# Performance work log

Hardware: AMD Instinct MI355X
Metric: run time of the kernel (lower is better)

## Reference

```python
"""Hybrid interleaved decoder trunk: 2 post-norm (DeepNorm) layers alternating
forgetting attention (FoX) and a causal multi-scale pooling mixer, each branch
widened Mamba-style with a SiLU gate path, with 16 Hymba-style meta tokens
prepended before the first layer and dropped at the end.

Inputs:
  x            (BATCH, SEQ, D_MODEL) float32
  meta_tokens  (N_META, D_MODEL)
  fox_w_in     (D_MODEL, 4*ATTN_WIDTH + N_HEADS)  columns: q | k | v | gate z | forget logits
  fox_b_f      (N_HEADS,)
  fox_w_out    (ATTN_WIDTH, D_MODEL)
  ln0_g, ln0_b (D_MODEL,)
  pool_w_in    (D_MODEL, 2*POOL_WIDTH)            columns: u | gate z
  pool_w_grp   (N_POOL_GROUPS, POOL_GROUP, POOL_GROUP)
  pool_scale   (POOL_WIDTH,)
  pool_w_out   (POOL_WIDTH, D_MODEL)
  ln1_g, ln1_b (D_MODEL,)
Output: (BATCH, SEQ, D_MODEL)
"""
import jax, jax.numpy as jnp
from jax import lax

D_MODEL = 2048
BATCH = 4
SEQ = 4096
DEPTH = 2

N_META = 16
N_MIXERS = 2
N_HEADS = 16
HEAD_DIM = D_MODEL // N_HEADS
ATTN_WIDTH = N_HEADS * HEAD_DIM
FOX_IN_COLS = 4 * ATTN_WIDTH + N_HEADS
Q_BLOCK = 128
POOL_WINDOWS = (2, 4, 8, 16)
N_POOL_GROUPS = len(POOL_WINDOWS)
POOL_WIDTH = D_MODEL
POOL_GROUP = POOL_WIDTH // N_POOL_GROUPS
POOL_IN_COLS = 2 * POOL_WIDTH
ALPHA = (2.0 * DEPTH) ** 0.25
BETA = (8.0 * DEPTH) ** -0.25
LN_EPS = 1e-5


def layer_norm(x, g, b):
    xf = x.astype(jnp.float32)
    mu = jnp.mean(xf, axis=-1, keepdims=True)
    var = jnp.mean(jnp.square(xf - mu), axis=-1, keepdims=True)
    y = (xf - mu) * lax.rsqrt(var + LN_EPS)
    return (y * g.astype(jnp.float32) + b.astype(jnp.float32)).astype(x.dtype)


def _fox_attend(q_blk, c_q, q_pos, k, v, c_k, k_pos):
    s = jnp.einsum('bhqd,bhkd->bhqk', q_blk, k).astype(jnp.float32) * (HEAD_DIM ** -0.5)
    s = s + c_q[..., :, None] - c_k[..., None, :]
    mask = k_pos[None, :] <= q_pos[:, None]
    s = jnp.where(mask[None, None], s, -jnp.inf)
    p = jax.nn.softmax(s, axis=-1)
    return jnp.einsum('bhqk,bhkd->bhqd', p.astype(v.dtype), v)


def fox_mixer(h, w_in, b_f, w_out):
    B, L, _ = h.shape
    proj = h @ w_in
    q, k, v, z, f = jnp.split(proj, [ATTN_WIDTH, 2 * ATTN_WIDTH, 3 * ATTN_WIDTH, 4 * ATTN_WIDTH], axis=-1)
    to_heads = lambda t: t.reshape(B, L, N_HEADS, HEAD_DIM).transpose(0, 2, 1, 3)
    q, k, v = to_heads(q), to_heads(k), to_heads(v)
    log_f = jax.nn.log_sigmoid(f.astype(jnp.float32) + b_f.astype(jnp.float32))
    c = jnp.cumsum(log_f, axis=1).transpose(0, 2, 1)
    k_pos = jnp.arange(L)
    o_meta = _fox_attend(q[:, :, :N_META], c[:, :, :N_META], k_pos[:N_META],
                         k[:, :, :N_META], v[:, :, :N_META], c[:, :, :N_META], k_pos[:N_META])
    n_blk = (L - N_META) // Q_BLOCK
    q_r = q[:, :, N_META:].reshape(B, N_HEADS, n_blk, Q_BLOCK, HEAD_DIM).transpose(2, 0, 1, 3, 4)
    c_r = c[:, :, N_META:].reshape(B, N_HEADS, n_blk, Q_BLOCK).transpose(2, 0, 1, 3)

    def block(args):
        q_blk, c_blk, idx = args
        q_pos = N_META + idx * Q_BLOCK + jnp.arange(Q_BLOCK)
        return _fox_attend(q_blk, c_blk, q_pos, k, v, c, k_pos)

    o_r = lax.map(block, (q_r, c_r, jnp.arange(n_blk)))
    o_r = o_r.transpose(1, 2, 0, 3, 4).reshape(B, N_HEADS, n_blk * Q_BLOCK, HEAD_DIM)
    o = jnp.concatenate([o_meta, o_r], axis=2).transpose(0, 2, 1, 3).reshape(B, L, ATTN_WIDTH)
    return (o * jax.nn.silu(z)) @ w_out


def pool_mixer(h, w_in, w_grp, scale, w_out):
    B, L, _ = h.shape
    proj = h @ w_in
    u, z = jnp.split(proj, [POOL_WIDTH], axis=-1)
    uf = u.astype(jnp.float32).reshape(B, L, N_POOL_GROUPS, POOL_GROUP)
    t1 = jnp.arange(1, L + 1, dtype=jnp.float32)
    outs = []
    for g, w in enumerate(POOL_WINDOWS):
        ug = uf[:, :, g]
        cs = jnp.pad(jnp.cumsum(ug, axis=1), ((0, 0), (w, 0), (0, 0)))
        win_sum = cs[:, w:] - cs[:, :L]
        cnt = jnp.minimum(t1, float(w))[None, :, None]
        outs.append(win_sum / cnt - ug)
    d = jnp.stack(outs, axis=2)
    d = jnp.einsum('blgc,gce->blge', d, w_grp.astype(jnp.float32)).reshape(B, L, POOL_WIDTH)
    d = (d * scale.astype(jnp.float32)).astype(z.dtype)
    return (d * jax.nn.silu(z)) @ w_out


def setup_inputs(seed: int = 0) -> dict:
    key = jax.random.key(seed)
    ks = jax.random.split(key, 14)
    n = jax.random.normal
    f32 = jnp.float32
    return {
        "x": n(ks[0], (BATCH, SEQ, D_MODEL), f32),
        "meta_tokens": n(ks[1], (N_META, D_MODEL), f32),
        "fox_w_in": n(ks[2], (D_MODEL, FOX_IN_COLS), f32) * D_MODEL ** -0.5,
        "fox_b_f": 2.0 + 0.5 * n(ks[3], (N_HEADS,), f32),
        "fox_w_out": n(ks[4], (ATTN_WIDTH, D_MODEL), f32) * ATTN_WIDTH ** -0.5 * BETA,
        "ln0_g": 1.0 + 0.02 * n(ks[5], (D_MODEL,), f32),
        "ln0_b": 0.02 * n(ks[6], (D_MODEL,), f32),
        "pool_w_in": n(ks[7], (D_MODEL, POOL_IN_COLS), f32) * D_MODEL ** -0.5,
        "pool_w_grp": n(ks[8], (N_POOL_GROUPS, POOL_GROUP, POOL_GROUP), f32) * POOL_GROUP ** -0.5,
        "pool_scale": 1.0 + 0.1 * n(ks[9], (POOL_WIDTH,), f32),
        "pool_w_out": n(ks[10], (POOL_WIDTH, D_MODEL), f32) * POOL_WIDTH ** -0.5 * BETA,
        "ln1_g": 1.0 + 0.02 * n(ks[11], (D_MODEL,), f32),
        "ln1_b": 0.02 * n(ks[12], (D_MODEL,), f32),
    }


def reference(x, meta_tokens, fox_w_in, fox_b_f, fox_w_out, ln0_g, ln0_b,
              pool_w_in, pool_w_grp, pool_scale, pool_w_out, ln1_g, ln1_b):
    B = x.shape[0]
    meta = jnp.broadcast_to(meta_tokens[None].astype(x.dtype), (B, N_META, D_MODEL))
    h = jnp.concatenate([meta, x], axis=1)
    norms = ((ln0_g, ln0_b), (ln1_g, ln1_b))
    for i in range(DEPTH):
        if i % N_MIXERS == 0:
            y = fox_mixer(h, fox_w_in, fox_b_f, fox_w_out)
        else:
            y = pool_mixer(h, pool_w_in, pool_w_grp, pool_scale, pool_w_out)
        g, b = norms[i]
        h = layer_norm(ALPHA * h + y, g, b)
    return h[:, N_META:]
```

## Files before the change

kernel.hip:

```cpp
#include <hip/hip_runtime.h>
#include <hip/hip_cooperative_groups.h>
#include <cstdio>
#include <cstdint>
namespace cg = cooperative_groups;

#ifndef MK_N_LAUNCHES
#define MK_N_LAUNCHES 1
#endif

#ifndef PROBE_DUP
#define PROBE_DUP -1
#endif
#define LAS __attribute__((address_space(3)))
typedef unsigned short bf16_t;
typedef short bf16x8 __attribute__((ext_vector_type(8)));
typedef short s16x4 __attribute__((ext_vector_type(4)));
typedef float f32x4 __attribute__((ext_vector_type(4)));
typedef float f32x2 __attribute__((ext_vector_type(2)));
typedef float f32x16 __attribute__((ext_vector_type(16)));
typedef unsigned u32x4 __attribute__((ext_vector_type(4)));
typedef unsigned u32x2 __attribute__((ext_vector_type(2)));

constexpr int DM = 2048, NB = 4, SEQ = 4096, NMETA = 16, NH = 16, HD = 128;
constexpr int M = NB * SEQ;
// ... 1 lines not shown
constexpr int SKV = SEQ + 64;
constexpr int N1 = 8192, N1F = 8208;
constexpr float ALPHA = 1.4142135623730951f;
constexpr float LN_EPS = 1e-5f;
constexpr float ATT_SCALE = 0.08838834764831845f;

constexpr size_t MiB = 1u << 20;
constexpr size_t WS_LOGF = 1 * MiB;
constexpr size_t WS_MB = 3 * MiB;
constexpr size_t WS_PM = 3 * MiB + 256 * 1024;
constexpr size_t WS_GM = 4 * MiB;
constexpr size_t WS_T0M = 4 * MiB + 64 * 1024;
constexpr size_t WS_H1MB = 4 * MiB + 192 * 1024;
constexpr size_t WS_UM = 4 * MiB + 256 * 1024;
constexpr size_t WS_STATS = 5 * MiB;
constexpr size_t WS_W1T = 8 * MiB;
constexpr size_t WS_WOT = 41 * MiB;
constexpr size_t WS_WPT = 49 * MiB;
constexpr size_t WS_WGT = 65 * MiB;
constexpr size_t WS_WO2T = 67 * MiB;
constexpr size_t WS_H0B = 76 * MiB;
constexpr size_t WS_Q = 140 * MiB;
constexpr size_t WS_K = 204 * MiB;
constexpr size_t WS_V = 269 * MiB;
constexpr size_t WS_Z = 334 * MiB;
constexpr size_t WS_END = 398 * MiB;

constexpr int LDS_BYTES = 135168;

__device__ __forceinline__ unsigned cvt_pk_bf16(float lo, float hi) { unsigned r; asm volatile("v_cvt_pk_bf16_f32 %0, %1, %2" : "=v"(r) : "v"(lo), "v"(hi)); return r; }
// ... 222 lines not shown
#pragma unroll
                    for (int n = 0; n < 2; ++n) { const f32x4 tv = *(const f32x4*)(T + off + bj * HALF + n * 16);
                        const f32x4 h1 = (tv - st.x) * st.y * gv[bj][n] + bv[bj][n];
                        *(f32x4*)(T + off + bj * HALF + n * 16) = h1 * ALPHA + acc[ai][bj][m][n]; }
            }
    }
};
}

namespace att {
constexpr int D = 128, NW = 8, QBLK = 32, KVBLK = 64, QB = 256;
constexpr int SHM_V = KVBLK * D * 2, SHM_K = KVBLK * D * 2;
constexpr int OFF_WS = 2 * SHM_V + 2 * SHM_K;
constexpr int OFF_NBK = OFF_WS + NW * 64 * 4;
constexpr int OFF_SCAN = OFF_NBK + SKV * 4;
constexpr int ATT_LDS = OFF_SCAN + 64;
constexpr float SCALE = ATT_SCALE;
constexpr float THR = 8.f;
#define KSWZ(row, colB) ((row) * 256 + ((colB) ^ (((row) & 7) << 4)))
#define SBAR() __builtin_amdgcn_sched_barrier(0)
__device__ __forceinline__ int v_st(int k, int c) { const int kk = (k & ~0xC) | ((k & 4) << 1) | ((k & 8) >> 1); return ((kk >> 3) * 4 + (c >> 5)) * 512 + ((kk & 7) * 32 + (c & 31)) * 2; }
__device__ __forceinline__ int v_rd_base(int lane) { return ((lane & 3) << 3) | (((lane >> 2) & 3) << 6) | (((lane >> 4) & 1) << 5) | (((lane >> 5) & 1) << 8); }
constexpr int v_rd_off(int d0, int ks, int half) { return d0 * 512 + ks * 4096 + half * 2048; }
__device__ __forceinline__ int crow(int r, int hi) { return (r & 3) + 8 * (r >> 2) + 4 * hi; }
__device__ __forceinline__ bf16x8 load8(const bf16_t* p) { return *reinterpret_cast<const bf16x8*>(p); }
__device__ __forceinline__ void mask_tile(f32x16& p0, f32x16& p1, int dq) {
    const float NEG = -__builtin_inff();
#pragma unroll
    for (int r = 0; r < 16; ++r) {
        const int c = (r & 3) + 8 * (r >> 2);
        if (dq - c < 0) p0[r] = NEG;
// ... 78 lines not shown
#define VMWN(n) asm volatile("s_waitcnt vmcnt(%0)" :: "i"(n) : "memory")
#define SLOAD_H(Kp, k0) do { S.st_v0 = load8o((Kp) + VDELTA, ROWB(k0, 0)); S.st_v1 = load8o((Kp) + VDELTA, ROWB(k0, 32));              \
                         S.st_k0 = load8o(Kp, ROWB(k0, 0)); S.st_k1 = load8o(Kp, ROWB(k0, 32)); } while (0)
#define SWRITE_HK(bf) do { *(bf16x8*)(K_lds + (bf) * SHM_K + kws) = S.st_k0; *(bf16x8*)(K_lds + (bf) * SHM_K + kws + 32 * 256) = S.st_k1; } while (0)
#define SWRITE_HV(bf) do { *(bf16x8*)(V_lds + (bf) * SHM_V + vst0) = S.st_v0; *(bf16x8*)(V_lds + (bf) * SHM_V + vst1) = S.st_v1; } while (0)
#define SWRITE_H(bf) do { SWRITE_HV(bf); SWRITE_HK(bf); } while (0)
__device__ __forceinline__ void prime(const BlockRef& cur, char* lds, Seam& S) {
    const int tid = threadIdx.x, wid = __builtin_amdgcn_readfirstlane(tid >> 6), lane = tid & 63, r32 = lane & 31, hi = lane >> 5;
    const int sr = tid >> 4, sc = (tid & 15) * 8, kws = KSWZ(sr, sc * 2); char* K_lds = lds + 2 * SHM_V;
    const unsigned rowoff = (unsigned)(sr * D + sc) * 2u, qoff = (unsigned)((wid * QBLK + r32) * D + hi * 8) * 2u;
#pragma unroll
    for (int d0 = 0; d0 < 8; ++d0) S.qr[d0] = load8o(cur.Q, qoff + d0 * 32);
    SLOAD_H(cur.K, 0); VMW(); SWRITE_HK(0);
    __syncthreads();
}
__device__ __forceinline__ void block(const BlockRef& cur, const BlockRef& nxt, char* lds, Seam& S, const bf16_t* __restrict__ Zg, bf16_t* __restrict__ G) {
    const int tid = threadIdx.x, wid = __builtin_amdgcn_readfirstlane(tid >> 6), lane = tid & 63, r32 = lane & 31, hi = lane >> 5;
    const int NT = (cur.P0 + QB - 1) / KVBLK + 1;
    const int qlo = cur.P0 + wid * QBLK, qm = qlo + r32 - 4 * hi;
    char* V_lds = lds; char* K_lds = lds + 2 * SHM_V;
    float* ws = (float*)(lds + OFF_WS) + wid * 64; float* li_l = ws; float* al_l = ws + 32;
    const float* nbk = (const float*)(lds + OFF_NBK);
    float m_reg = -1e30f, l_reg = 0; f32x16 o[4] = {};
    const int sr = tid >> 4, sc = (tid & 15) * 8, vst0 = v_st(sr, sc), vst1 = v_st(32 + sr, sc), kws = KSWZ(sr, sc * 2);
    const int vb0 = (int)(uintptr_t)V_lds + v_rd_base(lane);
    const bf16_t* Kh = cur.K;
    const unsigned rowoff = (unsigned)(sr * D + sc) * 2u, qoff = (unsigned)((wid * QBLK + r32) * D + hi * 8) * 2u;
#define RESC(a) do { if (__any((a) < 1.f)) { if (hi == 0) al_l[r32] = (a); asm volatile("s_waitcnt lgkmcnt(0)" ::: "memory");              \
                     _Pragma("unroll") for (int d_ = 0; d_ < 4; ++d_) _Pragma("unroll") for (int r = 0; r < 16; ++r) o[d_][r] *= al_l[crow(r, hi)]; } } while (0)
#define KBASE(t) ((t) * KVBLK)
#define MASKT(P0_, P1_, t) do { const int kb_ = KBASE(t); if (kb_ + KVBLK - 1 > qlo) mask_tile(P0_, P1_, qm - kb_); } while (0)
#define SEAM_K0() do { VMWN(8); SWRITE_HK(0); SBAR(); } while (0)
    f32x16 pA0, pA1, pB0, pB1; float mnA, mnB, alA, alB; bf16x8 pa0, pa1, pa2, pa3;
    SWRITE_HV(0); SBAR();
    if (NT > 1) SLOAD_H(Kh, KBASE(1));
    SBAR(); qkt<0>(pA0, pA1, K_lds, nbk, r32, hi, S.qr);
    MASKT(pA0, pA1, 0); partialSM(pA0, pA1, m_reg, mnA, alA);
    if (NT > 1) { VMW(); SWRITE_H(1); }
    __syncthreads();
#define HALF_STEP(PX0, PX1, mnX, alX, PY0, PY1, alY, t, KB, VB, SB) do {                                                      \
        SBAR(); qkt<KB>(PX0, PX1, K_lds, nbk + (t) * KVBLK, r32, hi, S.qr);                                                   \
        finishSM(PY0, PY1, alY, l_reg, pa0, pa1, pa2, pa3); SBAR();                                                           \
        if ((t) + 1 < NT) { SLOAD_H(Kh, KBASE((t) + 1)); SBAR(); }                                                        \
        pv_tile<VB>(o, vb0, pa0, pa1, pa2, pa3); MASKT(PX0, PX1, (t)); partialSM(PX0, PX1, m_reg, mnX, alX);                  \
        __syncthreads();                                                                                                      \
        if ((t) + 1 < NT) { VMW(); SWRITE_H(SB); }                                                                            \
        RESC(alX); __syncthreads(); } while (0)
    for (int t = 1; t + 1 < NT; t += 2) {
        HALF_STEP(pB0, pB1, mnB, alB, pA0, pA1, alA, t, 1, 0, 0);
        HALF_STEP(pA0, pA1, mnA, alA, pB0, pB1, alB, t + 1, 0, 1, 1);
    }
    SLOAD_H(nxt.K, 0); SBAR();
#pragma unroll
    for (int d0 = 0; d0 < 8; ++d0) S.qr[d0] = load8o(nxt.Q, qoff + d0 * 32);
    SBAR();
    finishSM(pA0, pA1, alA, l_reg, pa0, pa1, pa2, pa3); SBAR();
    pv_tile<0>(o, vb0, pa0, pa1, pa2, pa3);
    SBAR(); SEAM_K0();
    if (hi == 0) li_l[r32] = l_reg; asm volatile("s_waitcnt lgkmcnt(0)" ::: "memory");
    {
        float* stgA = (float*)(lds + (wid < 4 ? SHM_V + wid * 4096 : 2 * SHM_V + SHM_K + (wid - 4) * 4096));
        float* stgB = (float*)(lds + ATT_LDS + wid * 4096);
        const bf16_t* zp = Zg + (size_t)(cur.row0 + wid * QBLK) * DM + cur.h * HD + (size_t)(lane >> 4) * DM + (lane & 15) * 8;
// ... 12 lines not shown
            for (int rr = 0; rr < 8; ++rr) { const int r = 8 * p + rr; float* dst = ((rr >> 2) ? stgB : stgA) + ((rr & 3) + 4 * hi) * 128 + r32;
#pragma unroll
                for (int d0 = 0; d0 < 4; ++d0) dst[d0 * 32] = o[d0][r] * rli[r]; }
            asm volatile("s_waitcnt lgkmcnt(0)" ::: "memory");
#pragma unroll
            for (int k = 0; k < 4; ++k) { const float* src = ((k >> 1) ? stgB : stgA) + (((k & 1) * 4 + (lane >> 4)) * 128 + (lane & 15) * 8);
                const f32x4 a0 = *(const f32x4*)src, a1 = *(const f32x4*)(src + 4); const u32x4 zw = zv[p][k];
                u32x4 w;
                w.x = cvt_pk_bf16(a0[0] * silu_f(bflo(zw.x)), a0[1] * silu_f(bfhi(zw.x))); w.y = cvt_pk_bf16(a0[2] * silu_f(bflo(zw.y)), a0[3] * silu_f(bfhi(zw.y)));
                w.z = cvt_pk_bf16(a1[0] * silu_f(bflo(zw.z)), a1[1] * silu_f(bfhi(zw.z))); w.w = cvt_pk_bf16(a1[2] * silu_f(bflo(zw.w)), a1[3] * silu_f(bfhi(zw.w)));
                *(u32x4*)(gp + (size_t)(16 * p + 4 * k) * DM) = w; }
            asm volatile("s_waitcnt lgkmcnt(0)" ::: "memory");
        }
    }
    __syncthreads();
#undef RESC
#undef KBASE
#undef MASKT
#undef SEAM_K0
#undef HALF_STEP
}
#undef ROWB
#undef VMWN
#undef SLOAD_H
#undef SWRITE_HK
#undef SWRITE_HV
#undef SWRITE_H

__device__ __forceinline__ void load_nbk(const float* __restrict__ lf, char* lds) {
    float* nbk = (float*)(lds + OFF_NBK); float* scr = (float*)(lds + OFF_SCAN);
// ... 4 lines not shown
    float incl = s;
#pragma unroll
    for (int off = 1; off < 64; off <<= 1) { const float t = __shfl_up(incl, off); if (lane >= off) incl += t; }
    if (lane == 63) scr[wid] = incl;
    __syncthreads();
    float wp = 0.f;
#pragma unroll
    for (int w = 0; w < 8; ++w) if (w < wid) wp += scr[w];
    float c = wp + incl - s;
    constexpr float INV = 1.0f / SCALE;
#pragma unroll
    for (int j = 0; j < 9; ++j) { c += v[j]; const int p = base + j; if (p < LTOT) { const int kk = p < NMETA ? p : p + 48; nbk[kk] = -c * INV; } }
    if (tid < 48) nbk[16 + tid] = -1e30f;
    __syncthreads();
}
struct Item { int bh, qb0, qb1; };
__device__ __forceinline__ Item decode(int L) { Item it; const int xcd = L & 7, k = L >> 3; it.bh = (k >> 3) * 8 + xcd; const int x = k & 7; it.qb0 = x; it.qb1 = 15 - x; return it; }
__device__ __forceinline__ BlockRef mkref(const Item& it, int pass, const bf16_t* Q, const bf16_t* K) {
    const int qb = pass ? it.qb1 : it.qb0; BlockRef r;
    r.Q = Q + ((size_t)it.bh * SEQ + (size_t)qb * QB) * D; r.K = K + (size_t)it.bh * SKV * D;
    r.P0 = 64 + qb * QB; r.row0 = (it.bh >> 4) * SEQ + qb * QB; r.h = it.bh & 15; return r;
}
__device__ __forceinline__ void attn_phase(char* lds, const bf16_t* Q, const bf16_t* K, const bf16_t* V, const bf16_t* Zg, bf16_t* G, const float* logf) {
    const int total = 512, stride = gridDim.x;
    int L = blockIdx.x; if (L >= total) return;
    Item it = decode(L); int pass = 0;
    BlockRef cur = mkref(it, 0, Q, K);
    load_nbk(logf + (size_t)it.bh * LTOT, lds);
    Seam S;
    prime(cur, lds, S);
    for (;;) {
        const bool more_pass = pass == 0, more_item = L + stride < total, last = !more_pass && !more_item;
        Item itn = it; int passn = pass + 1, Ln = L;
        if (!more_pass) { passn = 0; Ln = more_item ? L + stride : L; itn = decode(Ln); }
        const BlockRef nxt = last ? cur : mkref(itn, passn, Q, K);
        block(cur, nxt, lds, S, Zg, G);
        if (last) break;
        if (itn.bh != it.bh) load_nbk(logf + (size_t)itn.bh * LTOT, lds);
        cur = nxt; it = itn; pass = passn; L = Ln;
    }
}
#undef VMW
#undef SBAR
#undef KSWZ
}

__device__ __forceinline__ f32x4 wave_gemm16(const bf16_t* __restrict__ A, int lda, const bf16_t* __restrict__ Bt, int ldb, int K, int lane) {
    const int fr = lane & 15, fq = lane >> 4;
    const bf16_t* ap = A + (size_t)fr * lda + fq * 8; const bf16_t* bp = Bt + (size_t)fr * ldb + fq * 8;
    f32x4 acc = {0.f, 0.f, 0.f, 0.f};
#pragma unroll 8
    for (int k0 = 0; k0 < K; k0 += 32) {
        const bf16x8 a = *(const bf16x8*)(ap + k0), b = *(const bf16x8*)(bp + k0);
        acc = __builtin_amdgcn_mfma_f32_16x16x32_bf16(a, b, acc, 0, 0, 0);
// ... 55 lines not shown
            asm volatile("s_waitcnt vmcnt(0)" ::: "memory");
        } else {
            XB_SPIN(xb_ld(&bar[XB_XGEN(b.x)]) == gen, bar);
            __builtin_amdgcn_fence(__ATOMIC_ACQUIRE, "agent");
            asm volatile("s_waitcnt vmcnt(0)" ::: "memory");
        }
    }
    __syncthreads();
}

struct Args {
    const float* x; const float* meta; const float* w_in; const float* b_f; const float* w_out; const float* ln0_g; const float* ln0_b;
    const float* pw_in; const float* pw_grp; const float* p_scale; const float* pw_out; const float* ln1_g; const float* ln1_b;
    float* out; unsigned char* ws; int ph_lo, ph_hi;
};
constexpr int N_PHASES = 10;

__device__ __forceinline__ void p0_transpose_item(const float* __restrict__ W, int K, int ldw, int nblk, bf16_t* __restrict__ WT, LAS float* scr, int item, int lane) {
    const int kb = item / nblk, nb = item % nblk, k0 = 64 * kb, n0 = 32 * nb;
#pragma unroll 8
    for (int i = 0; i < 32; ++i) { const int kk = 2 * i + (lane >> 5); scr[kk * 33 + (lane & 31)] = W[(size_t)(k0 + kk) * ldw + n0 + (lane & 31)]; }
    LDS_WAIT(); asm volatile("" ::: "memory");
    const int c = lane & 7;
#pragma unroll
    for (int j = 0; j < 4; ++j) { const int n = (lane >> 3) + 8 * j; const LAS float* s = scr + (8 * c) * 33 + n;
        u32x4 o; o.x = cvt_pk_bf16(s[0 * 33], s[1 * 33]); o.y = cvt_pk_bf16(s[2 * 33], s[3 * 33]); o.z = cvt_pk_bf16(s[4 * 33], s[5 * 33]); o.w = cvt_pk_bf16(s[6 * 33], s[7 * 33]);
        *(u32x4*)(WT + (size_t)(n0 + n) * K + k0 + 8 * c) = o; }
    LDS_WAIT(); asm volatile("" ::: "memory");
}
__device__ __forceinline__ void row_to_bf16(const float* __restrict__ xrow, bf16_t* __restrict__ orow, int lane) {
    const f32x4* xr = (const f32x4*)xrow + lane; u32x2* o8 = (u32x2*)orow + lane;
// ... 17 lines not shown
    for (int j = 0; j < 8; ++j) {
        const f32x4 gv = ((const f32x4*)g)[lane + 64 * j], bv = ((const f32x4*)bb)[lane + 64 * j];
        const f32x4 y = (v[j] - mean) * rstd * gv + bv;
        if (of) ((f32x4*)of)[lane + 64 * j] = y;
        if (ob) { u32x2 w; w.x = cvt_pk_bf16(y[0], y[1]); w.y = cvt_pk_bf16(y[2], y[3]); ((u32x2*)ob)[lane + 64 * j] = w; }
    }
}

__global__ void __launch_bounds__(512, 2) fwd(Args a) {
    extern __shared__ __attribute__((aligned(16))) unsigned char lds[];
    const int tid = threadIdx.x, lane = tid & 63, wid = __builtin_amdgcn_readfirstlane(tid >> 6);
    const int G = gridDim.x, bx = blockIdx.x;
    const int gw = bx * 8 + wid, NGW = G * 8;
    unsigned char* ws = a.ws;
    float* LOGF = (float*)(ws + WS_LOGF); bf16_t* MB = (bf16_t*)(ws + WS_MB); float* PM = (float*)(ws + WS_PM); bf16_t* GM = (bf16_t*)(ws + WS_GM);
    float* T0M = (float*)(ws + WS_T0M); bf16_t* H1MB = (bf16_t*)(ws + WS_H1MB); float* UM = (float*)(ws + WS_UM); float* STATS = (float*)(ws + WS_STATS);
    bf16_t* W1T = (bf16_t*)(ws + WS_W1T); bf16_t* WOT = (bf16_t*)(ws + WS_WOT); bf16_t* WPT = (bf16_t*)(ws + WS_WPT); bf16_t* WGT = (bf16_t*)(ws + WS_WGT); bf16_t* WO2T = (bf16_t*)(ws + WS_WO2T);
    bf16_t* H0B = (bf16_t*)(ws + WS_H0B); bf16_t* GB = H0B; bf16_t* EB = H0B;
    bf16_t* QB_ = (bf16_t*)(ws + WS_Q); bf16_t* H1B = QB_;
    bf16_t* KB_ = (bf16_t*)(ws + WS_K); bf16_t* UB = KB_;
    bf16_t* VB_ = (bf16_t*)(ws + WS_V); bf16_t* Z1B = VB_;
    bf16_t* ZB = (bf16_t*)(ws + WS_Z); bf16_t* DPB = ZB;
    const int lo = a.ph_lo, hi = a.ph_hi;
    volatile LAS unsigned* bst = (volatile LAS unsigned*)((LAS unsigned char*)lds + 131072);
    if (tid < 2) bst[tid] = 0u;
    __syncthreads();
    unsigned* BARW = (unsigned*)ws;
    XcdBarrier bar; bar.bar = BARW; bar.x = 0; bar.st = bst;
#ifdef ONLY_PHASE
#define IN(k) ((k) == ONLY_PHASE && lo <= (k) && (k) < hi)
#else
#define IN(k) (lo <= (k) && (k) < hi)
#endif
#define SEAM(k) do { if (IN(k) && IN((k) + 1)) { if ((k) == 0) { cg::this_grid().sync(); bar = xcd_barrier_post(BARW, bst); } else xcd_barrier(bar); } } while (0)

    if (IN(0)) {
        if (bx == 0) for (int e = tid; e < XCD_BAR_WORDS; e += 512) BARW[e] = 0u;
        LAS float* scr = (LAS float*)((LAS unsigned char*)lds + wid * 8448);
        constexpr int I1 = 32 * 256, IO = 32 * 64, IP = 32 * 128, IG1 = 8 * 16, IO2 = 32 * 64;
        constexpr int NITEMS = I1 + IO + IP + 4 * IG1 + IO2;
        for (int it = gw; it < NITEMS; it += NGW) {
            int r = it;
            if (r < I1) { p0_transpose_item(a.w_in, DM, N1F, 256, W1T, scr, r, lane); continue; } r -= I1;
            if (r < IO) { p0_transpose_item(a.w_out, DM, DM, 64, WOT, scr, r, lane); continue; } r -= IO;
            if (r < IP) { p0_transpose_item(a.pw_in, DM, 2 * DM, 128, WPT, scr, r, lane); continue; } r -= IP;
            if (r < 4 * IG1) { const int gq = r / IG1; p0_transpose_item(a.pw_grp + (size_t)gq * 512 * 512, 512, 512, 16, WGT + (size_t)gq * 512 * 512, scr, r % IG1, lane); continue; } r -= 4 * IG1;
            p0_transpose_item(a.pw_out, DM, DM, 64, WO2T, scr, r, lane);
        }
        for (int e = bx * 512 + tid; e < 16 * DM; e += G * 512) { const int k = e >> 4, n = e & 15; const float w = a.w_in[(size_t)k * N1F + N1 + n];
            W1T[(size_t)(N1 + n) * DM + k] = (bf16_t)(cvt_pk_bf16(w, 0.f) & 0xffffu); }
        for (int m = gw; m < M; m += NGW) row_to_bf16(a.x + (size_t)m * DM, H0B + (size_t)m * DM, lane);
        for (int m = gw; m < NMETA; m += NGW) row_to_bf16(a.meta + (size_t)m * DM, MB + (size_t)m * DM, lane);
// ... 21 lines not shown
            } else {
                const int t2 = t - 513;
                const f32x4 acc = wave_gemm16(H0B + (size_t)t2 * 16 * DM, DM, W1T + (size_t)N1 * DM, DM, DM, lane);
                const float bf = a.b_f[fr];
#pragma unroll
                for (int i = 0; i < 4; ++i) { const int row = t2 * 16 + 4 * fq + i, b = row >> 12, ii = row & 4095;
                    LOGF[(size_t)(b * NH + fr) * LTOT + NMETA + ii] = logsig_f(acc[i] + bf); }
            }
        }
        pg8::Gemm g{H0B, W1T, DM, DM, DM, 0}; pg8::StaticOrder S; S.init(M, N1, G, bx);
        pg8::EpiQKVZ E{QB_, KB_, VB_, ZB};
        pg8::gemm_phase<pg8::EpiQKVZ, pg8::StaticOrder, true>((LAS unsigned char*)lds, g, S, E);
    }
    SEAM(1);

    if (IN(2)) {
        for (int task = gw; task < 256; task += NGW) {
            const int h = task >> 4, i = task & 15; const float bf = a.b_f[h];
            const float q0 = PM[(size_t)i * N1F + h * HD + 2 * lane], q1 = PM[(size_t)i * N1F + h * HD + 2 * lane + 1];
            float ci = 0.f; for (int p = 0; p <= i; ++p) ci += logsig_f(PM[(size_t)p * N1F + N1 + h] + bf);
            float cj = 0.f, mx = -1e30f, l = 0.f, o0 = 0.f, o1 = 0.f;
            for (int j = 0; j <= i; ++j) {
                cj += logsig_f(PM[(size_t)j * N1F + N1 + h] + bf);
                const float k0 = PM[(size_t)j * N1F + 2048 + h * HD + 2 * lane], k1 = PM[(size_t)j * N1F + 2048 + h * HD + 2 * lane + 1];
                const float s = wave_sum(q0 * k0 + q1 * k1) * ATT_SCALE + ci - cj;
                const float mn = fmaxf(mx, s), al = __expf(mx - mn), p = __expf(s - mn);
                const float v0 = PM[(size_t)j * N1F + 4096 + h * HD + 2 * lane], v1 = PM[(size_t)j * N1F + 4096 + h * HD + 2 * lane + 1];
                l = l * al + p; o0 = o0 * al + p * v0; o1 = o1 * al + p * v1; mx = mn;
            }
            const float z0 = PM[(size_t)i * N1F + 6144 + h * HD + 2 * lane], z1 = PM[(size_t)i * N1F + 6144 + h * HD + 2 * lane + 1];
            const float rl = 1.0f / l;
            *(unsigned*)(GM + (size_t)i * DM + h * HD + 2 * lane) = cvt_pk_bf16(o0 * rl * silu_f(z0), o1 * rl * silu_f(z1));
        }
        att::attn_phase((char*)lds, QB_, KB_, VB_, ZB, GB, LOGF);
    }
    SEAM(2);

    if (IN(3)) {
        const int fr = lane & 15, fq = lane >> 4;
        for (int t = gw; t < 128; t += NGW) {
            const f32x4 acc = wave_gemm16(GM, DM, WOT + (size_t)t * 16 * DM, DM, DM, lane);
#pragma unroll
            for (int i = 0; i < 4; ++i) { const int r = 4 * fq + i, n = t * 16 + fr; T0M[(size_t)r * DM + n] = ALPHA * a.meta[(size_t)r * DM + n] + acc[i]; }
        }
        pg8::Gemm g{GB, WOT, DM, DM, DM, 0}; pg8::StaticOrder S; S.init(M, DM, G, bx);
        pg8::EpiT0 E{a.x, a.out};
        pg8::gemm_phase<pg8::EpiT0, pg8::StaticOrder, true>((LAS unsigned char*)lds, g, S, E);
    }
    SEAM(3);

    if (IN(4)) {
        for (int m = gw; m < M + NMETA; m += NGW) {
            if (m < M) ln_row(a.out + (size_t)m * DM, a.ln0_g, a.ln0_b, H1B + (size_t)m * DM, nullptr, STATS + 2 * (size_t)m, lane);
            else ln_row(T0M + (size_t)(m - M) * DM, a.ln0_g, a.ln0_b, H1MB + (size_t)(m - M) * DM, nullptr, nullptr, lane);
        }
    }
    SEAM(4);

    if (IN(5)) {
        const int fr = lane & 15, fq = lane >> 4;
        for (int t = gw; t < 128; t += NGW) {
            const f32x4 acc = wave_gemm16(H1MB, DM, WPT + (size_t)t * 16 * DM, DM, DM, lane);
#pragma unroll
            for (int i = 0; i < 4; ++i) UM[(size_t)(4 * fq + i) * DM + t * 16 + fr] = acc[i];
        }
        pg8::Gemm g{H1B, WPT, DM, DM, DM, 0}; pg8::StaticOrder S; S.init(M, 2 * DM, G, bx);
        pg8::EpiSplit2 E{UB, Z1B};
        pg8::gemm_phase<pg8::EpiSplit2, pg8::StaticOrder, true>((LAS unsigned char*)lds, g, S, E);
    }
    SEAM(5);

    if (IN(6)) {
        for (int it = bx * 512 + tid; it < (M / 32) * 256; it += G * 512) {
            const int chunk = it & 255, run = it >> 8, c0 = chunk * 8, gq = c0 >> 9, w = 2 << gq; const float invw = 1.0f / (float)w;
            const int row0 = run * 32, b = row0 >> 12, i0 = row0 & 4095;
            const bf16_t* Ub = UB + (size_t)(b * SEQ) * DM + c0; const float* Um = UM + c0;
            float sum[8];
#pragma unroll
            for (int e = 0; e < 8; ++e) sum[e] = 0.f;
            for (int j = 1; j < w; ++j) { const int i = i0 - j;
                if (i >= 0) { const u32x4 q = *(const u32x4*)(Ub + (size_t)i * DM);
                    sum[0] += bflo(q.x); sum[1] += bfhi(q.x); sum[2] += bflo(q.y); sum[3] += bfhi(q.y); sum[4] += bflo(q.z); sum[5] += bfhi(q.z); sum[6] += bflo(q.w); sum[7] += bfhi(q.w); }
                else { const f32x4 p0 = *(const f32x4*)(Um + (size_t)(16 + i) * DM), p1 = *(const f32x4*)(Um + (size_t)(16 + i) * DM + 4);
                    sum[0] += p0[0]; sum[1] += p0[1]; sum[2] += p0[2]; sum[3] += p0[3]; sum[4] += p1[0]; sum[5] += p1[1]; sum[6] += p1[2]; sum[7] += p1[3]; } }
#pragma unroll 4
            for (int s = 0; s < 32; ++s) { const int i = i0 + s;
                const u32x4 q = *(const u32x4*)(Ub + (size_t)i * DM);
                float f[8] = {bflo(q.x), bfhi(q.x), bflo(q.y), bfhi(q.y), bflo(q.z), bfhi(q.z), bflo(q.w), bfhi(q.w)};
                float d[8];
#pragma unroll
                for (int e = 0; e < 8; ++e) { sum[e] += f[e]; d[e] = sum[e] * invw - f[e]; }
                u32x4 o; o.x = cvt_pk_bf16(d[0], d[1]); o.y = cvt_pk_bf16(d[2], d[3]); o.z = cvt_pk_bf16(d[4], d[5]); o.w = cvt_pk_bf16(d[6], d[7]);
                *(u32x4*)(DPB + (size_t)(row0 + s) * DM + c0) = o;
                const int io = i - w + 1;
                if (io >= 0) { const u32x4 r = *(const u32x4*)(Ub + (size_t)io * DM);
                    sum[0] -= bflo(r.x); sum[1] -= bfhi(r.x); sum[2] -= bflo(r.y); sum[3] -= bfhi(r.y); sum[4] -= bflo(r.z); sum[5] -= bfhi(r.z); sum[6] -= bflo(r.w); sum[7] -= bfhi(r.w); }
                else { const f32x4 p0 = *(const f32x4*)(Um + (size_t)(16 + io) * DM), p1 = *(const f32x4*)(Um + (size_t)(16 + io) * DM + 4);
                    sum[0] -= p0[0]; sum[1] -= p0[1]; sum[2] -= p0[2]; sum[3] -= p0[3]; sum[4] -= p1[0]; sum[5] -= p1[1]; sum[6] -= p1[2]; sum[7] -= p1[3]; } }
        }
    }
    SEAM(6);

    if (IN(7)) {
        pg8::Gemm g{DPB, WGT, DM, 512, 512, 2}; pg8::StaticOrder S; S.init(M, DM, G, bx);
        pg8::EpiGate E{Z1B, a.p_scale, EB};
        pg8::gemm_phase<pg8::EpiGate, pg8::StaticOrder, true>((LAS unsigned char*)lds, g, S, E);
    }
    SEAM(7);

    if (IN(8)) {
        pg8::Gemm g{EB, WO2T, DM, DM, DM, 0}; pg8::StaticOrder S; S.init(M, DM, G, bx);
        pg8::EpiT1 E{a.out, STATS, a.ln0_g, a.ln0_b};
        pg8::gemm_phase<pg8::EpiT1, pg8::StaticOrder, true>((LAS unsigned char*)lds, g, S, E);
    }
    SEAM(8);

    if (IN(9)) {
        for (int m = gw; m < M; m += NGW) ln_row(a.out + (size_t)m * DM, a.ln1_g, a.ln1_b, nullptr, a.out + (size_t)m * DM, nullptr, lane);
    }
#undef IN
#undef SEAM
}

extern "C" void kernel_launch(void* const* d_in, const int* in_sizes, int n_in, void* d_out, int out_size, void* d_ws, size_t ws_size, hipStream_t stream) {
    static int grid = 0;
    if (grid == 0) {
        if (n_in != 13 || in_sizes[0] != M * DM || out_size != M * DM || ws_size < WS_END) { fprintf(stderr, "kernel_launch: shape/workspace mismatch (n_in %d, in0 %d, out %d, ws %zu)\n", n_in, n_in > 0 ? in_sizes[0] : -1, out_size, ws_size); grid = -1; return; }
        int dev = 0, cus = 0, per_cu = 0;
        (void)hipGetDevice(&dev); (void)hipDeviceGetAttribute(&cus, hipDeviceAttributeMultiprocessorCount, dev);
        if (hipFuncSetAttribute((const void*)fwd, hipFuncAttributeMaxDynamicSharedMemorySize, LDS_BYTES) != hipSuccess) { fprintf(stderr, "kernel_launch: hipFuncSetAttribute failed\n"); grid = -1; return; }
        if (hipOccupancyMaxActiveBlocksPerMultiprocessor(&per_cu, (const void*)fwd, 512, LDS_BYTES) != hipSuccess || per_cu < 1) { fprintf(stderr, "kernel_launch: occupancy query says %d\n", per_cu); per_cu = 1; }
        (void)hipGetLastError();
// ... 19 lines not shown
```

Baseline: 1.715 ms.

## Skip negligible leading KV tiles via norm bounds and use atomic work queues

Adds a prep phase that stores the per-head forget-gate cumulative bias and, for each 64-key tile, the maximum squared key norm and maximum bias. Each attention block uses Cauchy-Schwarz to bound the scores of every key tile, relative to a lower bound on the row maximum taken from the diagonal score. It then starts the KV loop past the leading tiles whose bound falls far below the row maximum. Attention items are also now pulled from per-XCC atomic queues instead of a static two-pass assignment, with the next item fetched during the current block. The cost is an extra grid-wide phase and barrier, atomic traffic, and skipped tiles that are treated as exactly zero contribution.

After: 1.613 ms. 5.9% less time.

```diff
diff --git a/kernel.hip b/kernel.hip
--- a/kernel.hip
+++ b/kernel.hip
@@ -39,6 +39,8 @@
 constexpr size_t WS_H1MB = 4 * MiB + 192 * 1024;
 constexpr size_t WS_UM = 4 * MiB + 256 * 1024;
 constexpr size_t WS_STATS = 5 * MiB;
+constexpr size_t WS_NBKG = 6 * MiB;
+constexpr size_t WS_TBG = 7 * MiB + 512 * 1024;
 constexpr size_t WS_W1T = 8 * MiB;
 constexpr size_t WS_WOT = 41 * MiB;
 constexpr size_t WS_WPT = 49 * MiB;
@@ -291,7 +293,8 @@
 constexpr int OFF_WS = 2 * SHM_V + 2 * SHM_K;
 constexpr int OFF_NBK = OFF_WS + NW * 64 * 4;
 constexpr int OFF_SCAN = OFF_NBK + SKV * 4;
-constexpr int ATT_LDS = OFF_SCAN + 64;
+constexpr int OFF_TB = OFF_SCAN + 256;
+constexpr int ATT_LDS = OFF_TB + 576;
 constexpr float SCALE = ATT_SCALE;
 constexpr float THR = 8.f;
 #define KSWZ(row, colB) ((row) * 256 + ((colB) ^ (((row) & 7) << 4)))
@@ -400,39 +403,83 @@
     SLOAD_H(cur.K, 0); VMW(); SWRITE_HK(0);
     __syncthreads();
 }
-__device__ __forceinline__ void block(const BlockRef& cur, const BlockRef& nxt, char* lds, Seam& S, const bf16_t* __restrict__ Zg, bf16_t* __restrict__ G) {
+struct Item { int bh, qb; };
+__device__ __forceinline__ Item decode(int id) { Item it; const int x = id >> 7, n = id & 127; it.bh = (n & 7) * 8 + x; it.qb = 15 - (n >> 3); return it; }
+__device__ __forceinline__ BlockRef mkref(int id, const bf16_t* Q, const bf16_t* K) {
+    const Item it = decode(id); BlockRef r;
+    r.Q = Q + ((size_t)it.bh * SEQ + (size_t)it.qb * QB) * D; r.K = K + (size_t)it.bh * SKV * D;
+    r.P0 = 64 + it.qb * QB; r.row0 = (it.bh >> 4) * SEQ + it.qb * QB; r.h = it.bh & 15; return r;
+}
+__device__ __forceinline__ int block(const BlockRef& cur, char* lds, Seam& S, const bf16_t* __restrict__ Qg, const bf16_t* __restrict__ Kg, const float* __restrict__ nbkg, const bf16_t* __restrict__ Zg, bf16_t* __restrict__ G) {
     const int tid = threadIdx.x, wid = __builtin_amdgcn_readfirstlane(tid >> 6), lane = tid & 63, r32 = lane & 31, hi = lane >> 5;
     const int NT = (cur.P0 + QB - 1) / KVBLK + 1;
     const int qlo = cur.P0 + wid * QBLK, qm = qlo + r32 - 4 * hi;
     char* V_lds = lds; char* K_lds = lds + 2 * SHM_V;
     float* ws = (float*)(lds + OFF_WS) + wid * 64; float* li_l = ws; float* al_l = ws + 32;
     const float* nbk = (const float*)(lds + OFF_NBK);
+    volatile float* ctlf = (volatile float*)(lds + OFF_SCAN); const float* tb = (const float*)(lds + OFF_TB);
     float m_reg = -1e30f, l_reg = 0; f32x16 o[4] = {};
     const int sr = tid >> 4, sc = (tid & 15) * 8, vst0 = v_st(sr, sc), vst1 = v_st(32 + sr, sc), kws = KSWZ(sr, sc * 2);
     const int vb0 = (int)(uintptr_t)V_lds + v_rd_base(lane);
     const bf16_t* Kh = cur.K;
     const unsigned rowoff = (unsigned)(sr * D + sc) * 2u, qoff = (unsigned)((wid * QBLK + r32) * D + hi * 8) * 2u;
+    int toff, NS, nxt_id;
+    {
+        u32x4 kd[8];
+        const unsigned koff = (unsigned)((cur.P0 + wid * QBLK + r32) * D + hi * 8) * 2u;
+#pragma unroll
+        for (int d0 = 0; d0 < 8; ++d0) kd[d0] = *reinterpret_cast<const u32x4*>((const char*)Kh + koff + d0 * 32);
+        const float nb_i = nbkg[cur.P0 + wid * QBLK + r32];
+        float ds = 0.f, qn = 0.f;
+#pragma unroll
+        for (int d0 = 0; d0 < 8; ++d0) { const u32x4 qq = *reinterpret_cast<const u32x4*>(&S.qr[d0]); const u32x4 kk = kd[d0];
+            ds += bflo(qq.x) * bflo(kk.x) + bfhi(qq.x) * bfhi(kk.x) + bflo(qq.y) * bflo(kk.y) + bfhi(qq.y) * bfhi(kk.y)
+                + bflo(qq.z) * bflo(kk.z) + bfhi(qq.z) * bfhi(kk.z) + bflo(qq.w) * bflo(kk.w) + bfhi(qq.w) * bfhi(kk.w);
+            qn += bflo(qq.x) * bflo(qq.x) + bfhi(qq.x) * bfhi(qq.x) + bflo(qq.y) * bflo(qq.y) + bfhi(qq.y) * bfhi(qq.y)
+                + bflo(qq.z) * bflo(qq.z) + bfhi(qq.z) * bfhi(qq.z) + bflo(qq.w) * bflo(qq.w) + bfhi(qq.w) * bfhi(qq.w); }
+        { auto rr = __builtin_amdgcn_permlane32_swap(__float_as_uint(ds), __float_as_uint(ds), false, false); ds = __uint_as_float(rr[0]) + __uint_as_float(rr[1]); }
+        { auto rr = __builtin_amdgcn_permlane32_swap(__float_as_uint(qn), __float_as_uint(qn), false, false); qn = __uint_as_float(rr[0]) + __uint_as_float(rr[1]); }
+        m_reg = ds + nb_i;
+        float mmin = m_reg, qmx = qn;
+#pragma unroll
+        for (int o_ = 1; o_ < 32; o_ <<= 1) { mmin = fminf(mmin, __shfl_xor(mmin, o_)); qmx = fmaxf(qmx, __shfl_xor(qmx, o_)); }
+        if (lane == 0) { ctlf[16 + wid] = mmin; ctlf[24 + wid] = qmx; }
+        __syncthreads();
+        float m_min = ctlf[16], q2 = ctlf[24];
+#pragma unroll
+        for (int w = 1; w < 8; ++w) { m_min = fminf(m_min, ctlf[16 + w]); q2 = fmaxf(q2, ctlf[24 + w]); }
+        nxt_id = ((volatile int*)ctlf)[8];
+        constexpr float C2 = 1.4426950408889634f * SCALE;
+        const int t = lane + 1;
+        const float bound = (sqrtf(q2 * tb[2 * t]) * 1.001f + tb[2 * t + 1] - m_min) * C2;
+        const bool nonskip = (t < NT) && !(bound < -160.f);
+        const unsigned long long mask = __ballot(nonskip);
+        const int t_start = mask ? __ffsll((unsigned long long)mask) : 1;
+        toff = __builtin_amdgcn_readfirstlane((t_start - 1) & ~1);
+        NS = NT - toff;
+    }
+    const BlockRef nxt = nxt_id < 0 ? cur : mkref(nxt_id, Qg, Kg);
 #define RESC(a) do { if (__any((a) < 1.f)) { if (hi == 0) al_l[r32] = (a); asm volatile("s_waitcnt lgkmcnt(0)" ::: "memory");              \
                      _Pragma("unroll") for (int d_ = 0; d_ < 4; ++d_) _Pragma("unroll") for (int r = 0; r < 16; ++r) o[d_][r] *= al_l[crow(r, hi)]; } } while (0)
-#define KBASE(t) ((t) * KVBLK)
+#define KBASE(t) (((t) + toff) * KVBLK)
 #define MASKT(P0_, P1_, t) do { const int kb_ = KBASE(t); if (kb_ + KVBLK - 1 > qlo) mask_tile(P0_, P1_, qm - kb_); } while (0)
 #define SEAM_K0() do { VMWN(8); SWRITE_HK(0); SBAR(); } while (0)
     f32x16 pA0, pA1, pB0, pB1; float mnA, mnB, alA, alB; bf16x8 pa0, pa1, pa2, pa3;
     SWRITE_HV(0); SBAR();
-    if (NT > 1) SLOAD_H(Kh, KBASE(1));
+    SLOAD_H(Kh, KBASE(1));
     SBAR(); qkt<0>(pA0, pA1, K_lds, nbk, r32, hi, S.qr);
-    MASKT(pA0, pA1, 0); partialSM(pA0, pA1, m_reg, mnA, alA);
-    if (NT > 1) { VMW(); SWRITE_H(1); }
+    partialSM(pA0, pA1, m_reg, mnA, alA);
+    VMW(); SWRITE_H(1);
     __syncthreads();
 #define HALF_STEP(PX0, PX1, mnX, alX, PY0, PY1, alY, t, KB, VB, SB) do {                                                      \
-        SBAR(); qkt<KB>(PX0, PX1, K_lds, nbk + (t) * KVBLK, r32, hi, S.qr);                                                   \
+        SBAR(); qkt<KB>(PX0, PX1, K_lds, nbk + KBASE(t), r32, hi, S.qr);                                                   \
         finishSM(PY0, PY1, alY, l_reg, pa0, pa1, pa2, pa3); SBAR();                                                           \
-        if ((t) + 1 < NT) { SLOAD_H(Kh, KBASE((t) + 1)); SBAR(); }                                                        \
+        if ((t) + 1 < NS) { SLOAD_H(Kh, KBASE((t) + 1)); SBAR(); }                                                        \
         pv_tile<VB>(o, vb0, pa0, pa1, pa2, pa3); MASKT(PX0, PX1, (t)); partialSM(PX0, PX1, m_reg, mnX, alX);                  \
         __syncthreads();                                                                                                      \
-        if ((t) + 1 < NT) { VMW(); SWRITE_H(SB); }                                                                            \
+        if ((t) + 1 < NS) { VMW(); SWRITE_H(SB); }                                                                            \
         RESC(alX); __syncthreads(); } while (0)
-    for (int t = 1; t + 1 < NT; t += 2) {
+    for (int t = 1; t + 1 < NS; t += 2) {
         HALF_STEP(pB0, pB1, mnB, alB, pA0, pA1, alA, t, 1, 0, 0);
         HALF_STEP(pA0, pA1, mnA, alA, pB0, pB1, alB, t + 1, 0, 1, 1);
     }
@@ -475,6 +522,7 @@
         }
     }
     __syncthreads();
+    return nxt_id;
 #undef RESC
 #undef KBASE
 #undef MASKT
@@ -509,30 +557,59 @@
     if (tid < 48) nbk[16 + tid] = -1e30f;
     __syncthreads();
 }
-struct Item { int bh, qb0, qb1; };
-__device__ __forceinline__ Item decode(int L) { Item it; const int xcd = L & 7, k = L >> 3; it.bh = (k >> 3) * 8 + xcd; const int x = k & 7; it.qb0 = x; it.qb1 = 15 - x; return it; }
-__device__ __forceinline__ BlockRef mkref(const Item& it, int pass, const bf16_t* Q, const bf16_t* K) {
-    const int qb = pass ? it.qb1 : it.qb0; BlockRef r;
-    r.Q = Q + ((size_t)it.bh * SEQ + (size_t)qb * QB) * D; r.K = K + (size_t)it.bh * SKV * D;
-    r.P0 = 64 + qb * QB; r.row0 = (it.bh >> 4) * SEQ + qb * QB; r.h = it.bh & 15; return r;
-}
-__device__ __forceinline__ void attn_phase(char* lds, const bf16_t* Q, const bf16_t* K, const bf16_t* V, const bf16_t* Zg, bf16_t* G, const float* logf) {
-    const int total = 512, stride = gridDim.x;
-    int L = blockIdx.x; if (L >= total) return;
-    Item it = decode(L); int pass = 0;
-    BlockRef cur = mkref(it, 0, Q, K);
-    load_nbk(logf + (size_t)it.bh * LTOT, lds);
+__device__ __forceinline__ void attn_prep(char* lds, const bf16_t* __restrict__ K, const float* __restrict__ logf, float* __restrict__ NBKG, float* __restrict__ TBG) {
+    const int tid = threadIdx.x, lane = tid & 63, wid = tid >> 6;
+    float* nbk = (float*)(lds + OFF_NBK); float* slot = (float*)(lds + ATT_LDS);
+    for (int w = blockIdx.x; w < 256; w += gridDim.x) {
+        const int bh = w >> 2, part = w & 3, t0 = part * 17, t1 = (t0 + 17 < 65) ? t0 + 17 : 65;
+        if (part == 0) {
+            load_nbk(logf + (size_t)bh * LTOT, lds);
+            for (int e = tid; e < SKV; e += 512) NBKG[(size_t)bh * SKV + e] = nbk[e];
+            if (tid < 65) { float mx = -3e38f; const int lo_ = tid * 64, cnt = tid == 0 ? NMETA : 64; for (int j = 0; j < cnt; ++j) mx = fmaxf(mx, nbk[lo_ + j]); TBG[((size_t)bh * 65 + tid) * 2 + 1] = mx; }
+        }
+        const bf16_t* Kb = K + (size_t)bh * SKV * D;
+        for (int t = t0; t < t1; ++t) {
+            float m2 = 0.f;
+#pragma unroll
+            for (int hf = 0; hf < 2; ++hf) { const int row = t * 64 + hf * 32 + (tid >> 4); const u32x4 v = *(const u32x4*)(Kb + (size_t)row * D + (tid & 15) * 8);
+                float ss = bflo(v.x) * bflo(v.x) + bfhi(v.x) * bfhi(v.x) + bflo(v.y) * bflo(v.y) + bfhi(v.y) * bfhi(v.y) + bflo(v.z) * bflo(v.z) + bfhi(v.z) * bfhi(v.z) + bflo(v.w) * bflo(v.w) + bfhi(v.w) * bfhi(v.w);
+                ss += __shfl_xor(ss, 1); ss += __shfl_xor(ss, 2); ss += __shfl_xor(ss, 4); ss += __shfl_xor(ss, 8);
+                m2 = fmaxf(m2, ss); }
+            m2 = fmaxf(m2, __shfl_xor(m2, 16)); m2 = fmaxf(m2, __shfl_xor(m2, 32));
+            if (lane == 0) slot[(t - t0) * 8 + wid] = m2;
+        }
+        __syncthreads();
+        if (tid < t1 - t0) { float mx = slot[tid * 8];
+#pragma unroll
+            for (int w2 = 1; w2 < 8; ++w2) mx = fmaxf(mx, slot[tid * 8 + w2]);
+            TBG[((size_t)bh * 65 + t0 + tid) * 2] = mx; }
+        __syncthreads();
+    }
+}
+__device__ __forceinline__ int pop_item(unsigned* qc, unsigned x0) {
+    for (unsigned i = 0; i < 8; ++i) { const unsigned q = (x0 + i) & 7u; const unsigned n = __hip_atomic_fetch_add(qc + 64 * q, 1u, __ATOMIC_RELAXED, __HIP_MEMORY_SCOPE_AGENT); if (n < 128u) return (int)(q * 128u + n); }
+    return -1;
+}
+__device__ __forceinline__ void attn_phase(char* lds, const bf16_t* Q, const bf16_t* K, const bf16_t* Zg, bf16_t* G, const float* NBKG, const float* TBG, unsigned* qc, unsigned xcc) {
+    const int tid = threadIdx.x;
+    volatile int* ctl = (volatile int*)(lds + OFF_SCAN);
+    float* nbk = (float*)(lds + OFF_NBK); float* tb = (float*)(lds + OFF_TB);
+    if (tid == 0) ctl[8] = pop_item(qc, xcc);
+    __syncthreads();
+    int cur_id = ctl[8];
+    __syncthreads();
+    if (cur_id < 0) return;
+    BlockRef cur = mkref(cur_id, Q, K);
     Seam S;
     prime(cur, lds, S);
     for (;;) {
-        const bool more_pass = pass == 0, more_item = L + stride < total, last = !more_pass && !more_item;
-        Item itn = it; int passn = pass + 1, Ln = L;
-        if (!more_pass) { passn = 0; Ln = more_item ? L + stride : L; itn = decode(Ln); }
-        const BlockRef nxt = last ? cur : mkref(itn, passn, Q, K);
-        block(cur, nxt, lds, S, Zg, G);
-        if (last) break;
-        if (itn.bh != it.bh) load_nbk(logf + (size_t)itn.bh * LTOT, lds);
-        cur = nxt; it = itn; pass = passn; L = Ln;
+        const int bh = decode(cur_id).bh, NTc = (cur.P0 + QB - 1) / KVBLK + 1;
+        if (tid == 0) ctl[8] = pop_item(qc, xcc);
+        { const float* src = NBKG + (size_t)bh * SKV; for (int e = tid * 4; e < NTc * 64; e += 2048) *(f32x4*)(nbk + e) = *(const f32x4*)(src + e);
+          const float* ts = TBG + (size_t)bh * 130; if (tid < 130) tb[tid] = ts[tid]; }
+        const int nxt_id = block(cur, lds, S, Q, K, NBKG + (size_t)bh * SKV, Zg, G);
+        if (nxt_id < 0) break;
+        cur_id = nxt_id; cur = mkref(cur_id, Q, K);
     }
 }
 #undef VMW
@@ -618,7 +695,7 @@
     const float* pw_in; const float* pw_grp; const float* p_scale; const float* pw_out; const float* ln1_g; const float* ln1_b;
     float* out; unsigned char* ws; int ph_lo, ph_hi;
 };
-constexpr int N_PHASES = 10;
+constexpr int N_PHASES = 11;
 
 __device__ __forceinline__ void p0_transpose_item(const float* __restrict__ W, int K, int ldw, int nblk, bf16_t* __restrict__ WT, LAS float* scr, int item, int lane) {
     const int kb = item / nblk, nb = item % nblk, k0 = 64 * kb, n0 = 32 * nb;
@@ -666,6 +743,7 @@
     const int gw = bx * 8 + wid, NGW = G * 8;
     unsigned char* ws = a.ws;
     float* LOGF = (float*)(ws + WS_LOGF); bf16_t* MB = (bf16_t*)(ws + WS_MB); float* PM = (float*)(ws + WS_PM); bf16_t* GM = (bf16_t*)(ws + WS_GM);
+    float* NBKG = (float*)(ws + WS_NBKG); float* TBG = (float*)(ws + WS_TBG);
     float* T0M = (float*)(ws + WS_T0M); bf16_t* H1MB = (bf16_t*)(ws + WS_H1MB); float* UM = (float*)(ws + WS_UM); float* STATS = (float*)(ws + WS_STATS);
     bf16_t* W1T = (bf16_t*)(ws + WS_W1T); bf16_t* WOT = (bf16_t*)(ws + WS_WOT); bf16_t* WPT = (bf16_t*)(ws + WS_WPT); bf16_t* WGT = (bf16_t*)(ws + WS_WGT); bf16_t* WO2T = (bf16_t*)(ws + WS_WO2T);
     bf16_t* H0B = (bf16_t*)(ws + WS_H0B); bf16_t* GB = H0B; bf16_t* EB = H0B;
@@ -687,7 +765,7 @@
 #define SEAM(k) do { if (IN(k) && IN((k) + 1)) { if ((k) == 0) { cg::this_grid().sync(); bar = xcd_barrier_post(BARW, bst); } else xcd_barrier(bar); } } while (0)
 
     if (IN(0)) {
-        if (bx == 0) for (int e = tid; e < XCD_BAR_WORDS; e += 512) BARW[e] = 0u;
+        if (bx == 0) for (int e = tid; e < 4096; e += 512) BARW[e] = 0u;
         LAS float* scr = (LAS float*)((LAS unsigned char*)lds + wid * 8448);
         constexpr int I1 = 32 * 256, IO = 32 * 64, IP = 32 * 128, IG1 = 8 * 16, IO2 = 32 * 64;
         constexpr int NITEMS = I1 + IO + IP + 4 * IG1 + IO2;
@@ -739,7 +817,10 @@
     }
     SEAM(1);
 
-    if (IN(2)) {
+    if (IN(2)) { att::attn_prep((char*)lds, KB_, LOGF, NBKG, TBG); }
+    SEAM(2);
+
+    if (IN(3)) {
         for (int task = gw; task < 256; task += NGW) {
             const int h = task >> 4, i = task & 15; const float bf = a.b_f[h];
             const float q0 = PM[(size_t)i * N1F + h * HD + 2 * lane], q1 = PM[(size_t)i * N1F + h * HD + 2 * lane + 1];
@@ -757,11 +838,11 @@
             const float rl = 1.0f / l;
             *(unsigned*)(GM + (size_t)i * DM + h * HD + 2 * lane) = cvt_pk_bf16(o0 * rl * silu_f(z0), o1 * rl * silu_f(z1));
         }
-        att::attn_phase((char*)lds, QB_, KB_, VB_, ZB, GB, LOGF);
-    }
-    SEAM(2);
-
-    if (IN(3)) {
+        att::attn_phase((char*)lds, QB_, KB_, ZB, GB, NBKG, TBG, BARW + 3584, xb_xcc_id());
+    }
+    SEAM(3);
+
+    if (IN(4)) {
         const int fr = lane & 15, fq = lane >> 4;
         for (int t = gw; t < 128; t += NGW) {
             const f32x4 acc = wave_gemm16(GM, DM, WOT + (size_t)t * 16 * DM, DM, DM, lane);
@@ -772,17 +853,17 @@
         pg8::EpiT0 E{a.x, a.out};
         pg8::gemm_phase<pg8::EpiT0, pg8::StaticOrder, true>((LAS unsigned char*)lds, g, S, E);
     }
-    SEAM(3);
-
-    if (IN(4)) {
+    SEAM(4);
+
+    if (IN(5)) {
         for (int m = gw; m < M + NMETA; m += NGW) {
             if (m < M) ln_row(a.out + (size_t)m * DM, a.ln0_g, a.ln0_b, H1B + (size_t)m * DM, nullptr, STATS + 2 * (size_t)m, lane);
             else ln_row(T0M + (size_t)(m - M) * DM, a.ln0_g, a.ln0_b, H1MB + (size_t)(m - M) * DM, nullptr, nullptr, lane);
         }
     }
-    SEAM(4);
-
-    if (IN(5)) {
+    SEAM(5);
+
+    if (IN(6)) {
         const int fr = lane & 15, fq = lane >> 4;
         for (int t = gw; t < 128; t += NGW) {
             const f32x4 acc = wave_gemm16(H1MB, DM, WPT + (size_t)t * 16 * DM, DM, DM, lane);
@@ -793,9 +874,9 @@
         pg8::EpiSplit2 E{UB, Z1B};
         pg8::gemm_phase<pg8::EpiSplit2, pg8::StaticOrder, true>((LAS unsigned char*)lds, g, S, E);
     }
-    SEAM(5);
-
-    if (IN(6)) {
+    SEAM(6);
+
+    if (IN(7)) {
         for (int it = bx * 512 + tid; it < (M / 32) * 256; it += G * 512) {
             const int chunk = it & 255, run = it >> 8, c0 = chunk * 8, gq = c0 >> 9, w = 2 << gq; const float invw = 1.0f / (float)w;
             const int row0 = run * 32, b = row0 >> 12, i0 = row0 & 4095;
@@ -824,23 +905,23 @@
                     sum[0] -= p0[0]; sum[1] -= p0[1]; sum[2] -= p0[2]; sum[3] -= p0[3]; sum[4] -= p1[0]; sum[5] -= p1[1]; sum[6] -= p1[2]; sum[7] -= p1[3]; } }
         }
     }
-    SEAM(6);
-
-    if (IN(7)) {
+    SEAM(7);
+
+    if (IN(8)) {
         pg8::Gemm g{DPB, WGT, DM, 512, 512, 2}; pg8::StaticOrder S; S.init(M, DM, G, bx);
         pg8::EpiGate E{Z1B, a.p_scale, EB};
         pg8::gemm_phase<pg8::EpiGate, pg8::StaticOrder, true>((LAS unsigned char*)lds, g, S, E);
     }
-    SEAM(7);
-
-    if (IN(8)) {
+    SEAM(8);
+
+    if (IN(9)) {
         pg8::Gemm g{EB, WO2T, DM, DM, DM, 0}; pg8::StaticOrder S; S.init(M, DM, G, bx);
         pg8::EpiT1 E{a.out, STATS, a.ln0_g, a.ln0_b};
         pg8::gemm_phase<pg8::EpiT1, pg8::StaticOrder, true>((LAS unsigned char*)lds, g, S, E);
     }
-    SEAM(8);
-
-    if (IN(9)) {
+    SEAM(9);
+
+    if (IN(10)) {
         for (int m = gw; m < M; m += NGW) ln_row(a.out + (size_t)m * DM, a.ln1_g, a.ln1_b, nullptr, a.out + (size_t)m * DM, nullptr, lane);
     }
 #undef IN
```
